# Optimization experiments

Hardware: AMD Instinct MI355X
Metric: run time of the kernel (lower is better)

The kernel has to match this reference:

```python
"""Hybrid parallel-branch decoder layer (Griffin-style gated merge of three token mixers).

Inputs:
  x         (BATCH, SEQ, D_MODEL)  residual stream
  mem       (BATCH, MEM_LEN, D_MODEL) fixed memory tokens
  positions (BATCH, SEQ) int32 absolute positions used by rotary embeddings
  per-layer parameters stacked along a leading DEPTH axis
Output:
  (BATCH, SEQ, D_MODEL)

Per layer: h = RMSNorm(x); one combined input projection of h is partitioned into
  branch A: DSA sparse attention (lightweight ReLU indexer -> top-k key gather) + SiLU gate path
  branch B: multi-head latent attention (low-rank q / kv, decoupled rotary key) + SiLU gate path
  branch M: 4-head cross-attention into the memory tokens + SiLU gate path
  three per-channel sigmoid merge gates (one per branch)
Each branch output * silu(gate path) is projected to D_MODEL, the branches are merged by
their sigmoid gates, and one output projection returns to the residual stream.
"""
import jax, jax.numpy as jnp
from jax import lax
import numpy as np

D_MODEL = 1024
BATCH = 8
SEQ = 2048
DEPTH = 1

MEM_LEN = 256
ROPE_THETA = 500000.0
EPS = 1e-6
NEG = -1e30
Q_BLOCK = 128
N_BRANCH = 3
BRANCH_WIDTH = 512
A_HEADS = 8
A_HEAD_DIM = 64
A_ROT = A_HEAD_DIM // 4
IDX_HEADS = 8
IDX_DIM = 64
TOPK_MAX = 256
B_HEADS = 8
B_NOPE = 64
B_ROPE = 32
B_VDIM = 64
B_QK = B_NOPE + B_ROPE
B_Q_RANK = 384
B_KV_RANK = 256
M_HEADS = 4
M_HEAD_DIM = 128

SPLITS = (
    A_HEADS * A_HEAD_DIM,
    A_HEADS * A_HEAD_DIM,
    A_HEADS * A_HEAD_DIM,
    IDX_HEADS * IDX_DIM,
    IDX_DIM,
    IDX_HEADS,
    BRANCH_WIDTH,
    B_Q_RANK,
    B_KV_RANK,
    B_ROPE,
    BRANCH_WIDTH,
    M_HEADS * M_HEAD_DIM,
    BRANCH_WIDTH,
    N_BRANCH * D_MODEL,
)
D_IN = (4 * A_HEADS * A_HEAD_DIM + IDX_DIM + IDX_HEADS + BRANCH_WIDTH
        + B_Q_RANK + B_KV_RANK + B_ROPE + BRANCH_WIDTH
        + M_HEADS * M_HEAD_DIM + BRANCH_WIDTH + N_BRANCH * D_MODEL)


def rms_norm(x, g):
    xf = x.astype(jnp.float32)
    y = xf * lax.rsqrt(jnp.mean(xf * xf, axis=-1, keepdims=True) + EPS)
    return (y * g.astype(jnp.float32)).astype(x.dtype)


def rope_tables(positions, rot_dim):
    inv_freq = ROPE_THETA ** (-(jnp.arange(0, rot_dim, 2, dtype=jnp.float32) / rot_dim))
    ang = positions.astype(jnp.float32)[..., None] * inv_freq
    return jnp.cos(ang), jnp.sin(ang)


def rotate(x, cos, sin):
    half = x.shape[-1] // 2
    x1 = x[..., :half].astype(jnp.float32)
    x2 = x[..., half:].astype(jnp.float32)
    return jnp.concatenate([x1 * cos - x2 * sin, x2 * cos + x1 * sin], axis=-1).astype(x.dtype)


def partial_rope(x, cos, sin):
    rd = 2 * cos.shape[-1]
    return jnp.concatenate([rotate(x[..., :rd], cos, sin), x[..., rd:]], axis=-1)


def to_blocks(t, nb):
    b = t.shape[0]
    return jnp.moveaxis(t.reshape((b, nb, Q_BLOCK) + t.shape[2:]), 1, 0)


def from_blocks(t):
    t = jnp.moveaxis(t, 0, 1)
    return t.reshape((t.shape[0], t.shape[1] * t.shape[2]) + t.shape[3:])


def dsa_attention(q, k, v, qi, ki, wi):
    """q,k,v (B,S,H,D); qi (B,S,HI,DI); ki (B,S,DI); wi (B,S,HI). Causal top-k sparse attention."""
    b, s, h, d = q.shape
    nb = s // Q_BLOCK
    topk = min(TOPK_MAX, s // 4)
    key_pos = jnp.arange(s)
    ki_f = ki.astype(jnp.float32)
    scale = d ** -0.5

    def one_block(args):
        qb, qib, wib, start = args
        q_pos = start + jnp.arange(Q_BLOCK)
        causal = key_pos[None, :] <= q_pos[:, None]
        dots = jnp.einsum('bqhc,bsc->bhqs', qib.astype(jnp.float32), ki_f) * (IDX_DIM ** -0.5)
        index = jnp.einsum('bhqs,bqh->bqs', jax.nn.relu(dots),
                           wib.astype(jnp.float32) * (IDX_HEADS ** -0.5))
        index = jnp.where(causal[None], index, NEG)
        _, idx = lax.top_k(index, topk)
        valid = idx <= q_pos[None, :, None]
        k_sel = jax.vmap(lambda kb, ib: kb[ib])(k, idx)
        v_sel = jax.vmap(lambda vb, ib: vb[ib])(v, idx)
        sc = jnp.einsum('bqhd,bqkhd->bhqk', qb, k_sel).astype(jnp.float32) * scale
        sc = jnp.where(valid[:, None], sc, NEG)
        p = jax.nn.softmax(sc, axis=-1).astype(v.dtype)
        return jnp.einsum('bhqk,bqkhd->bqhd', p, v_sel)

    starts = jnp.arange(nb) * Q_BLOCK
    out = lax.map(one_block, (to_blocks(q, nb), to_blocks(qi, nb), to_blocks(wi, nb), starts))
    return from_blocks(out)


def causal_attention(q, k, v):
    """Dense causal attention swept over 128-query blocks. q,k (B,S,H,Dq); v (B,S,H,Dv)."""
    b, s, h, dq = q.shape
    nb = s // Q_BLOCK
    key_pos = jnp.arange(s)
    scale = dq ** -0.5

    def one_block(args):
        qb, start = args
        q_pos = start + jnp.arange(Q_BLOCK)
        sc = jnp.einsum('bqhd,bkhd->bhqk', qb, k).astype(jnp.float32) * scale
        sc = jnp.where((key_pos[None, :] <= q_pos[:, None])[None, None], sc, NEG)
        p = jax.nn.softmax(sc, axis=-1).astype(v.dtype)
        return jnp.einsum('bhqk,bkhd->bqhd', p, v)

    starts = jnp.arange(nb) * Q_BLOCK
    return from_blocks(lax.map(one_block, (to_blocks(q, nb), starts)))


def setup_inputs(seed: int = 0) -> dict:
    key = jax.random.key(seed)
    ks = jax.random.split(key, 24)
    f32 = jnp.float32

    def w(k, shape, fan_in):
        return jax.random.normal(k, shape, f32) * (fan_in ** -0.5)

    def gain(k, shape):
        return 1.0 + 0.02 * jax.random.normal(k, shape, f32)

    x = jax.random.normal(ks[0], (BATCH, SEQ, D_MODEL), f32)
    mem = jax.random.normal(ks[1], (BATCH, MEM_LEN, D_MODEL), f32)
    offsets = jax.random.randint(ks[2], (BATCH, 1), 0, 4096, dtype=jnp.int32)
    positions = offsets + jnp.arange(SEQ, dtype=jnp.int32)[None, :]
    return {
        "x": x,
        "mem": mem,
        "positions": positions,
        "g_norm": gain(ks[3], (DEPTH, D_MODEL)),
        "w_in": w(ks[4], (DEPTH, D_MODEL, D_IN), D_MODEL),
        "g_qn_a": gain(ks[5], (DEPTH, A_HEAD_DIM)),
        "g_kn_a": gain(ks[6], (DEPTH, A_HEAD_DIM)),
        "g_cq": gain(ks[7], (DEPTH, B_Q_RANK)),
        "g_ckv": gain(ks[8], (DEPTH, B_KV_RANK)),
        "w_uq": w(ks[9], (DEPTH, B_Q_RANK, B_HEADS * B_QK), B_Q_RANK),
        "w_ukv": w(ks[10], (DEPTH, B_KV_RANK, B_HEADS * (B_NOPE + B_VDIM)), B_KV_RANK),
        "g_qn_b": gain(ks[11], (DEPTH, B_QK)),
        "g_kn_b": gain(ks[12], (DEPTH, B_QK)),
        "g_mem": gain(ks[13], (DEPTH, D_MODEL)),
        "w_mem_kv": w(ks[14], (DEPTH, D_MODEL, 2 * M_HEADS * M_HEAD_DIM), D_MODEL),
        "g_qn_m": gain(ks[15], (DEPTH, M_HEAD_DIM)),
        "g_kn_m": gain(ks[16], (DEPTH, M_HEAD_DIM)),
        "w_branch": w(ks[17], (DEPTH, N_BRANCH, BRANCH_WIDTH, D_MODEL), BRANCH_WIDTH),
        "w_out": w(ks[18], (DEPTH, D_MODEL, D_MODEL), D_MODEL),
    }


def reference(x, mem, positions, g_norm, w_in, g_qn_a, g_kn_a, g_cq, g_ckv, w_uq, w_ukv,
              g_qn_b, g_kn_b, g_mem, w_mem_kv, g_qn_m, g_kn_m, w_branch, w_out):
    b, s, _ = x.shape
    m_len = mem.shape[1]
    cos_a, sin_a = rope_tables(positions, A_ROT)
    cos_b, sin_b = rope_tables(positions, B_ROPE)
    split_at = [int(o) for o in np.cumsum(SPLITS)[:-1]]

    for layer in range(DEPTH):
        h = rms_norm(x, g_norm[layer])
        proj = h @ w_in[layer]
        (q_a, k_a, v_a, q_i, k_i, w_i, z_a, c_q, c_kv, k_rope, z_b, q_m, z_m,
         gate_logits) = jnp.split(proj, split_at, axis=-1)

        q_a = partial_rope(rms_norm(q_a.reshape(b, s, A_HEADS, A_HEAD_DIM), g_qn_a[layer]),
                           cos_a[:, :, None], sin_a[:, :, None])
        k_a = partial_rope(rms_norm(k_a.reshape(b, s, A_HEADS, A_HEAD_DIM), g_kn_a[layer]),
                           cos_a[:, :, None], sin_a[:, :, None])
        v_a = v_a.reshape(b, s, A_HEADS, A_HEAD_DIM)
        q_i = partial_rope(q_i.reshape(b, s, IDX_HEADS, IDX_DIM), cos_a[:, :, None], sin_a[:, :, None])
        k_i = partial_rope(k_i, cos_a, sin_a)
        o_a = dsa_attention(q_a, k_a, v_a, q_i, k_i, w_i)

        q_b = (rms_norm(c_q, g_cq[layer]) @ w_uq[layer]).reshape(b, s, B_HEADS, B_QK)
        kv_b = (rms_norm(c_kv, g_ckv[layer]) @ w_ukv[layer]).reshape(b, s, B_HEADS, B_NOPE + B_VDIM)
        k_nope, v_b = kv_b[..., :B_NOPE], kv_b[..., B_NOPE:]
        k_b = jnp.concatenate(
            [k_nope, jnp.broadcast_to(k_rope[:, :, None, :], (b, s, B_HEADS, B_ROPE))], axis=-1)
        q_b = rms_norm(q_b, g_qn_b[layer])
        k_b = rms_norm(k_b, g_kn_b[layer])
        q_b = jnp.concatenate(
            [q_b[..., :B_NOPE], rotate(q_b[..., B_NOPE:], cos_b[:, :, None], sin_b[:, :, None])], axis=-1)
        k_b = jnp.concatenate(
            [k_b[..., :B_NOPE], rotate(k_b[..., B_NOPE:], cos_b[:, :, None], sin_b[:, :, None])], axis=-1)
        o_b = causal_attention(q_b, k_b, v_b)

        kv_m = (rms_norm(mem, g_mem[layer]) @ w_mem_kv[layer]).reshape(b, m_len, 2, M_HEADS, M_HEAD_DIM)
        k_m = rms_norm(kv_m[:, :, 0], g_kn_m[layer])
        v_m = kv_m[:, :, 1]
        q_m = rms_norm(q_m.reshape(b, s, M_HEADS, M_HEAD_DIM), g_qn_m[layer])
        sc_m = jnp.einsum('bqhd,bmhd->bhqm', q_m, k_m).astype(jnp.float32) * (M_HEAD_DIM ** -0.5)
        p_m = jax.nn.softmax(sc_m, axis=-1).astype(v_m.dtype)
        o_m = jnp.einsum('bhqm,bmhd->bqhd', p_m, v_m)

        ys = jnp.stack([
            o_a.reshape(b, s, BRANCH_WIDTH) * jax.nn.silu(z_a),
            o_b.reshape(b, s, BRANCH_WIDTH) * jax.nn.silu(z_b),
            o_m.reshape(b, s, BRANCH_WIDTH) * jax.nn.silu(z_m),
        ], axis=0)
        branch = jnp.einsum('nbsw,nwd->nbsd', ys, w_branch[layer])
        gates = jax.nn.sigmoid(
            gate_logits.reshape(b, s, N_BRANCH, D_MODEL).astype(jnp.float32)).astype(x.dtype)
        merged = jnp.einsum('bsnd,nbsd->bsd', gates, branch)
        x = x + merged @ w_out[layer]
    return x
```

## Files before the change

### kernel.hip

```cpp
#include <hip/hip_runtime.h>
#include <cstdio>
#include <cstdint>
namespace pg8 {
#define PG8_LAS __attribute__((address_space(3)))
typedef unsigned short bf16_t;
typedef short bf16x8 __attribute__((ext_vector_type(8)));
typedef float f32x4 __attribute__((ext_vector_type(4)));
typedef unsigned u32x4 __attribute__((ext_vector_type(4)));
constexpr int BM = 256, BK = 64, HALF = 128, HTB = HALF * BK * 2  , STAGE_BYTES = 8 * HTB, NXCD = 8, WGM = 8;

__host__ __device__ __forceinline__ int lds_byte(int r, int c) { const int st = (r >> 4) * 2 + (c >> 5), rr = r & 15, cc = c & 31, ob = rr * 64 + cc * 2; return st * 1024 + (ob ^ (((ob >> 9) & 1) << 5)); }
__host__ __device__ __forceinline__ void stage_rc(int b, int& R, int& C) { const int st = b / 1024, sb = b % 1024, swz = sb ^ (((sb >> 9) & 1) << 5); R = (st >> 1) * 16 + swz / 64; C = (st & 1) * 32 + (swz % 64) / 2; }
__host__ __device__ __forceinline__ int perm32(int rho) { const int n = rho >> 4, i = rho & 15; return 8 * (i >> 2) + 4 * n + (i & 3); }

struct Unit { int pm, pn; };
struct Gemm { const bf16_t* A; const bf16_t* Bt; int M, N, K, lda; };

struct StaticOrder {
    int nM, nN, nwg, G, c;
    __host__ __device__ void init(int M, int N, int G_, int c_) { nM = M / BM; nN = N / BM; nwg = nM * nN; G = G_; c = c_; }
    __host__ __device__ bool next(int i, Unit& u) const {
        const long L = (long)i * G + c; if (L >= nwg) return false;
        int wgid = (int)L; { const int q = nwg / NXCD, r = nwg % NXCD, xcd = wgid % NXCD, off = wgid / NXCD; wgid = (xcd < r ? xcd * (q + 1) : r * (q + 1) + (xcd - r) * q) + off; }
        const int nig = WGM * nN, gid = wgid / nig, fm = gid * WGM, gsz = (nM - fm) < WGM ? (nM - fm) : WGM;
// ... 205 lines not shown
constexpr size_t WS_P = 76 * MiB;
constexpr size_t WS_QB = 196 * MiB;
constexpr size_t WS_KVB = 220 * MiB;
constexpr size_t WS_G1 = 196 * MiB;
constexpr size_t WS_END = 256 * MiB;
constexpr size_t DO_VTA = 0;
constexpr size_t DO_VTB = 16 * MiB;
constexpr size_t DO_KB = 32 * MiB;
constexpr size_t DO_G0 = 0;

constexpr int REP_P0 = 1, REP_PH = 1, REP_G1 = 1, REP_G2 = 1, REP_IDX = 1, REP_ATT = 1, REP_G4 = 1, REP_G5 = 1;
constexpr int REP_IDX1 = 1, REP_SEL = 1;
constexpr int ATT_STRIP = 0;
constexpr int EXTRA_SYNCS = 0, REP_TR = 1, DUMMY_POST1 = 0, DUMMY_POST2 = 0;
constexpr int LDS_BYTES = 147456;
constexpr int LDS_SLOT = LDS_BYTES - 64;

__device__ __forceinline__ unsigned pk2(float lo, float hi) { f32x2_t v = {lo, hi}; bf16x2_t b = __builtin_convertvector(v, bf16x2_t); return __builtin_bit_cast(unsigned, b); }
__device__ __forceinline__ float bflo(unsigned w) { return __uint_as_float(w << 16); }
__device__ __forceinline__ float bfhi(unsigned w) { return __uint_as_float(w & 0xffff0000u); }
__device__ __forceinline__ float bf1(bf16 b) { return __uint_as_float(((unsigned)b) << 16); }
#define UNPACK8(W_, V_) do { V_[0] = bflo((W_)[0]); V_[1] = bfhi((W_)[0]); V_[2] = bflo((W_)[1]); V_[3] = bfhi((W_)[1]); V_[4] = bflo((W_)[2]); V_[5] = bfhi((W_)[2]); V_[6] = bflo((W_)[3]); V_[7] = bfhi((W_)[3]); } while (0)
#define PACK8(V_) (v4u){pk2(V_[0], V_[1]), pk2(V_[2], V_[3]), pk2(V_[4], V_[5]), pk2(V_[6], V_[7])}
__device__ __forceinline__ float wave_sum(float v) {
#pragma unroll
    for (int o = 1; o < 64; o <<= 1) v += __shfl_xor(v, o);
    return v;
}
#define LDS_WAIT() asm volatile("s_waitcnt lgkmcnt(0)" ::: "memory")

__device__ __forceinline__ int win_src(int d) {
    if (d < 2120) return d;
    if (d < 2792) return d + 512;
    if (d < 3816) return d + 1024;
    if (d < 3840) return -1;
    if (d < 4352) return d - 3840 + 2120;
    if (d < 4864) return d - 4352 + 3304;
    return d - 4864 + 4840;
}
template <bool REMAP>
__device__ __forceinline__ void transpose_item(const float* W, int K, int N, int Npad, bf16* WT, LAS float* scr, int item, int lane) {
    const int nblk = Npad / 32, kb = item / nblk, nb = item % nblk, k0 = 64 * kb, n0 = 32 * nb;
    const int n4 = 4 * (lane & 7);
    const int nn = REMAP ? win_src(n0 + n4) : n0 + n4; const bool ok = nn >= 0 && nn < N;
#pragma unroll
    for (int i = 0; i < 8; ++i) { const int kk = 8 * i + (lane >> 3);
        f32x4 v = (f32x4){0.f, 0.f, 0.f, 0.f}; if (ok) v = *(const f32x4*)(W + (size_t)(k0 + kk) * N + nn);
        LAS float* d = scr + kk * 33 + n4; d[0] = v[0]; d[1] = v[1]; d[2] = v[2]; d[3] = v[3]; }
    LDS_WAIT(); asm volatile("" ::: "memory");
    const int c = lane & 7;
#pragma unroll
    for (int j = 0; j < 4; ++j) { const int n = (lane >> 3) + 8 * j; const LAS float* s = scr + (8 * c) * 33 + n;
        v4u o; o.x = pk2(s[0 * 33], s[1 * 33]); o.y = pk2(s[2 * 33], s[3 * 33]); o.z = pk2(s[4 * 33], s[5 * 33]); o.w = pk2(s[6 * 33], s[7 * 33]);
        *(v4u*)(WT + (size_t)(n0 + n) * K + k0 + 8 * c) = o; }
    LDS_WAIT(); asm volatile("" ::: "memory");
}
__device__ __forceinline__ void rms_row_1024(const float* xrow, const float* g, bf16* orow, int lane) {
    const f32x4* xr = (const f32x4*)xrow + lane; const f32x4* gr = (const f32x4*)g + lane;
    f32x4 v[4]; float s = 0.f;
#pragma unroll
    for (int j = 0; j < 4; ++j) { v[j] = xr[64 * j]; s += (v[j].x * v[j].x + v[j].y * v[j].y) + (v[j].z * v[j].z + v[j].w * v[j].w); }
    const float rstd = 1.0f / sqrtf(wave_sum(s) * (1.f / 1024.f) + EPS);
    v2u* o8 = (v2u*)orow + lane;
#pragma unroll
    for (int j = 0; j < 4; ++j) { const f32x4 gg = gr[64 * j]; v2u w; w.x = pk2(v[j].x * rstd * gg.x, v[j].y * rstd * gg.y); w.y = pk2(v[j].z * rstd * gg.z, v[j].w * rstd * gg.w); o8[64 * j] = w; }
}

#define ROPE8(v, sub, c8, s8) do { _Pragma("unroll") for (int j_ = 0; j_ < 8; ++j_) { const float pv_ = __shfl_xor(v[j_], 1); \
        const float r0_ = v[j_] * c8[j_] - pv_ * s8[j_], r1_ = v[j_] * c8[j_] + pv_ * s8[j_]; v[j_] = (sub) == 0 ? r0_ : ((sub) == 1 ? r1_ : v[j_]); } } while (0)

__device__ __forceinline__ void post1_row(const bf16* Prow, bf16* Orow, const float* ra, const float (&ga)[8], const float (&gk)[8], const float (&gq)[8], const float (&gc)[8], const float (&gm)[8], float* WIrow, int lane) {
    const int sub = lane & 7;
    const v4u z4 = (v4u){0u, 0u, 0u, 0u};
    const v4u w_qa = *(const v4u*)(Prow + C_QA + 8 * lane);
    const v4u w_ka = *(const v4u*)(Prow + C_KA + 8 * lane);
    const v4u w_qi = *(const v4u*)(Prow + C_QI + 8 * lane);
    const v4u w_qm = *(const v4u*)(Prow + C_QM + 8 * lane);
    v4u w_ki = z4, w_cq = z4, w_ckv = z4; float w_wi = 0.f;
    if (lane < 8) { w_ki = *(const v4u*)(Prow + C_KI + 8 * lane); w_wi = bf1(Prow[C_WI + lane]); }
    if (lane < 48) w_cq = *(const v4u*)(Prow + C_CQ + 8 * lane);
    if (lane < 32) w_ckv = *(const v4u*)(Prow + C_CKV + 8 * lane);
    float c8[8], s8[8];
    { const f32x4 r0 = *(const f32x4*)(ra), r1 = *(const f32x4*)(ra + 4), r2 = *(const f32x4*)(ra + 8), r3 = *(const f32x4*)(ra + 12);
      c8[0] = r0[0]; c8[1] = r0[1]; c8[2] = r0[2]; c8[3] = r0[3]; c8[4] = r1[0]; c8[5] = r1[1]; c8[6] = r1[2]; c8[7] = r1[3];
      s8[0] = r2[0]; s8[1] = r2[1]; s8[2] = r2[2]; s8[3] = r2[3]; s8[4] = r3[0]; s8[5] = r3[1]; s8[6] = r3[2]; s8[7] = r3[3]; }
    { float v[8]; UNPACK8(w_qa, v); float ss = 0.f;
#pragma unroll
      for (int j = 0; j < 8; ++j) ss += v[j] * v[j];
      ss += __shfl_xor(ss, 1); ss += __shfl_xor(ss, 2); ss += __shfl_xor(ss, 4);
      const float rstd = 1.0f / sqrtf(ss * (1.f / 64.f) + EPS);
#pragma unroll
      for (int j = 0; j < 8; ++j) v[j] = v[j] * rstd * ga[j];
      ROPE8(v, sub, c8, s8);
#pragma unroll
      for (int j = 0; j < 8; ++j) v[j] *= SCALE_A;
      *(v4u*)(Orow + C_QA + 8 * lane) = PACK8(v); }
    { float v[8]; UNPACK8(w_ka, v); float ss = 0.f;
#pragma unroll
      for (int j = 0; j < 8; ++j) ss += v[j] * v[j];
      ss += __shfl_xor(ss, 1); ss += __shfl_xor(ss, 2); ss += __shfl_xor(ss, 4);
      const float rstd = 1.0f / sqrtf(ss * (1.f / 64.f) + EPS);
#pragma unroll
      for (int j = 0; j < 8; ++j) v[j] = v[j] * rstd * gk[j];
      ROPE8(v, sub, c8, s8);
      *(v4u*)(Orow + C_KA + 8 * lane) = PACK8(v); }
    { float v[8]; UNPACK8(w_qi, v);
      ROPE8(v, sub, c8, s8);
      *(v4u*)(Orow + C_QI + 8 * lane) = PACK8(v); }
    { float v[8]; UNPACK8(w_ki, v);
      ROPE8(v, sub, c8, s8);
      if (lane < 8) *(v4u*)(Orow + C_KI + 8 * lane) = PACK8(v); }
    if (lane < 8) WIrow[lane] = w_wi * SCALE_I;
    { float v[8]; UNPACK8(w_cq, v); float ss = 0.f;
#pragma unroll
      for (int j = 0; j < 8; ++j) ss += v[j] * v[j];
      ss = wave_sum(ss); const float rstd = 1.0f / sqrtf(ss * (1.f / 384.f) + EPS);
      if (lane < 48) {
#pragma unroll
          for (int j = 0; j < 8; ++j) v[j] = v[j] * rstd * gq[j];
          *(v4u*)(Orow + C_CQ + 8 * lane) = PACK8(v); } }
    { float v[8]; UNPACK8(w_ckv, v); float ss = 0.f;
#pragma unroll
      for (int j = 0; j < 8; ++j) ss += v[j] * v[j];
      ss = wave_sum(ss); const float rstd = 1.0f / sqrtf(ss * (1.f / 256.f) + EPS);
      if (lane < 32) {
#pragma unroll
          for (int j = 0; j < 8; ++j) v[j] = v[j] * rstd * gc[j];
          *(v4u*)(Orow + C_CKV + 8 * lane) = PACK8(v); } }
    { float v[8]; UNPACK8(w_qm, v); float ss = 0.f;
#pragma unroll
      for (int j = 0; j < 8; ++j) ss += v[j] * v[j];
      ss += __shfl_xor(ss, 1); ss += __shfl_xor(ss, 2); ss += __shfl_xor(ss, 4); ss += __shfl_xor(ss, 8);
      const float rstd = 1.0f / sqrtf(ss * (1.f / 128.f) + EPS);
#pragma unroll
      for (int j = 0; j < 8; ++j) v[j] = v[j] * rstd * gm[j] * SCALE_M;
      *(v4u*)(Orow + C_QM + 8 * lane) = PACK8(v); }
}

__device__ __forceinline__ void km_row(bf16* row, const float* gkm, int lane) {
    v4u w = *(const v4u*)(row + 8 * lane); float v[8]; UNPACK8(w, v); float ss = 0.f;
#pragma unroll
    for (int j = 0; j < 8; ++j) ss += v[j] * v[j];
    ss += __shfl_xor(ss, 1); ss += __shfl_xor(ss, 2); ss += __shfl_xor(ss, 4); ss += __shfl_xor(ss, 8);
    const float rstd = 1.0f / sqrtf(ss * (1.f / 128.f) + EPS);
#pragma unroll
    for (int j = 0; j < 8; ++j) v[j] = v[j] * rstd * gkm[8 * (lane & 15) + j];
    *(v4u*)(row + 8 * lane) = PACK8(v);
}

__device__ __forceinline__ void transpose_v(const bf16* src, int pitch, int col0, int hstride, int H, int DV, int S, int nb, bf16* dst, int gw, int NGW, int lane) {
    const int ndq = DV / 64, nsc = S / 64, ntask = nb * H * nsc * ndq;
    for (int task = gw; task < ntask; task += NGW) {
        int x = task; const int dq = x % ndq; x /= ndq; const int sc = x % nsc; x /= nsc; const int h = x % H; const int b = x / H;
        const int s = sc * 64 + lane;
        const bf16* srow = src + (size_t)(b * S + s) * pitch + col0 + h * hstride + dq * 64;
        bf16* drow = dst + ((size_t)((b * H + h) * DV + dq * 64)) * S + s;
        v4u wv[8];
#pragma unroll
        for (int c = 0; c < 8; ++c) wv[c] = *(const v4u*)(srow + 8 * c);
#pragma unroll
        for (int c = 0; c < 8; ++c) { const v4u w = wv[c];
            drow[(size_t)(8 * c + 0) * S] = (bf16)(w.x & 0xffffu); drow[(size_t)(8 * c + 1) * S] = (bf16)(w.x >> 16);
            drow[(size_t)(8 * c + 2) * S] = (bf16)(w.y & 0xffffu); drow[(size_t)(8 * c + 3) * S] = (bf16)(w.y >> 16);
            drow[(size_t)(8 * c + 4) * S] = (bf16)(w.z & 0xffffu); drow[(size_t)(8 * c + 5) * S] = (bf16)(w.z >> 16);
            drow[(size_t)(8 * c + 6) * S] = (bf16)(w.w & 0xffffu); drow[(size_t)(8 * c + 7) * S] = (bf16)(w.w >> 16); }
    }
}

__device__ __forceinline__ void post2_row(const bf16* QBrow, bf16* QOrow, const bf16* KVBrow, const bf16* Prow, bf16* KBrow, const float* rb, const float (&gqv)[12], const float (&gkv)[12], LAS float* scr, int lane) {
    const int hd = lane >> 3, d0 = 12 * (lane & 7);
    float vq[12], vk[12], cc[12], sn[12];
    { const v2u* p = (const v2u*)(QBrow + 12 * lane);
      const v2u w0 = p[0], w1 = p[1], w2 = p[2];
      bf16 kr[12];
#pragma unroll
      for (int e = 0; e < 12; ++e) { const int d = d0 + e; kr[e] = d < 64 ? KVBrow[hd * 128 + d] : Prow[C_KR + d - 64]; }
#pragma unroll
      for (int e = 0; e < 12; ++e) { const int d = d0 + e; const int i = (d - 64) & 15; cc[e] = d < 64 ? 1.f : rb[i]; sn[e] = d < 64 ? 0.f : rb[16 + i]; }
      vq[0] = bflo(w0.x); vq[1] = bfhi(w0.x); vq[2] = bflo(w0.y); vq[3] = bfhi(w0.y); vq[4] = bflo(w1.x); vq[5] = bfhi(w1.x); vq[6] = bflo(w1.y); vq[7] = bfhi(w1.y);
      vq[8] = bflo(w2.x); vq[9] = bfhi(w2.x); vq[10] = bflo(w2.y); vq[11] = bfhi(w2.y);
#pragma unroll
      for (int e = 0; e < 12; ++e) vk[e] = bf1(kr[e]); }
    float sq = 0.f, sk = 0.f;
#pragma unroll
    for (int e = 0; e < 12; ++e) { sq += vq[e] * vq[e]; sk += vk[e] * vk[e]; }
    sq += __shfl_xor(sq, 1); sq += __shfl_xor(sq, 2); sq += __shfl_xor(sq, 4);
    sk += __shfl_xor(sk, 1); sk += __shfl_xor(sk, 2); sk += __shfl_xor(sk, 4);
    const float rq = 1.0f / sqrtf(sq * (1.f / 96.f) + EPS), rk = 1.0f / sqrtf(sk * (1.f / 96.f) + EPS);
#pragma unroll
    for (int e = 0; e < 12; ++e) { vq[e] = vq[e] * rq * gqv[e]; vk[e] = vk[e] * rk * gkv[e]; scr[12 * lane + e] = vq[e]; scr[768 + 12 * lane + e] = vk[e]; }
    LDS_WAIT(); asm volatile("" ::: "memory");
    float oq[12], ok[12];
#pragma unroll
    for (int e = 0; e < 12; ++e) { const int d = d0 + e;
        if (d < 64) { oq[e] = vq[e]; ok[e] = vk[e]; }
        else { const bool first = d < 80; const int off = first ? 16 : -16; const float pq = scr[12 * lane + e + off], pk = scr[768 + 12 * lane + e + off];
               oq[e] = first ? vq[e] * cc[e] - pq * sn[e] : vq[e] * cc[e] + pq * sn[e];
               ok[e] = first ? vk[e] * cc[e] - pk * sn[e] : vk[e] * cc[e] + pk * sn[e]; }
        oq[e] *= SCALE_B; }
    LDS_WAIT(); asm volatile("" ::: "memory");
    v2u* q = (v2u*)(QOrow + 12 * lane); v2u* k = (v2u*)(KBrow + 12 * lane);
#pragma unroll
    for (int i = 0; i < 3; ++i) { v2u w; w.x = pk2(oq[4 * i], oq[4 * i + 1]); w.y = pk2(oq[4 * i + 2], oq[4 * i + 3]); q[i] = w;
                                  v2u u; u.x = pk2(ok[4 * i], ok[4 * i + 1]); u.y = pk2(ok[4 * i + 2], ok[4 * i + 3]); k[i] = u; }
}

__device__ __forceinline__ int next_unit(unsigned* ctr, volatile LAS int* slot) {
    __syncthreads();
    if (threadIdx.x == 0) *slot = (int)atomicAdd(ctr, 1u);
    __syncthreads();
// ... 20 lines not shown
        const int nmine = (ntile - w + 7) >> 3;
        const int ngrp = (nmine + 3) >> 2;
        const bf16* kbase = P + (size_t)(rowbase + n) * PP + C_KI + 8 * g;
        bf16x8 kb[2][4][2];
#define IDX_LOAD(BUF, GRP) do { _Pragma("unroll") for (int j_ = 0; j_ < 4; ++j_) { const int tile_ = w + 8 * (4 * (GRP) + j_); const int tl_ = tile_ < ntile ? tile_ : 0; \
            const bf16* kr_ = kbase + (size_t)(16 * tl_) * PP; kb[BUF][j_][0] = *(const bf16x8*)(kr_); kb[BUF][j_][1] = *(const bf16x8*)(kr_ + 32); } } while (0)
#define IDX_COMP(BUF, GRP) do { _Pragma("unroll") for (int j_ = 0; j_ < 4; ++j_) { const int tile_ = w + 8 * (4 * (GRP) + j_); if (tile_ < ntile) { \
            f32x4 idx_ = (f32x4){0.f, 0.f, 0.f, 0.f}; \
            _Pragma("unroll") for (int h_ = 0; h_ < 8; ++h_) { f32x4 a_ = (f32x4){0.f, 0.f, 0.f, 0.f}; \
                a_ = __builtin_amdgcn_mfma_f32_16x16x32_bf16(kb[BUF][j_][0], qf[h_][0], a_, 0, 0, 0); \
                a_ = __builtin_amdgcn_mfma_f32_16x16x32_bf16(kb[BUF][j_][1], qf[h_][1], a_, 0, 0, 0); \
                _Pragma("unroll") for (int i_ = 0; i_ < 4; ++i_) idx_[i_] = __builtin_fmaf(wq[h_], __builtin_fmaxf(a_[i_], 0.f), idx_[i_]); } \
            { const int k0_ = 16 * tile_ + 4 * g; LAS float* d_ = sc + n * SCP + k0_ + (k0_ >> 5); d_[0] = idx_[0]; d_[1] = idx_[1]; d_[2] = idx_[2]; d_[3] = idx_[3]; } } } } while (0)
        if (ngrp > 0) IDX_LOAD(0, 0);
        for (int gp = 0; gp < ngrp; gp += 2) {
            if (gp + 1 < ngrp) IDX_LOAD(1, gp + 1);
            IDX_COMP(0, gp);
            if (gp + 1 < ngrp) { if (gp + 2 < ngrp) IDX_LOAD(0, gp + 2); IDX_COMP(1, gp + 1); }
        }
#undef IDX_LOAD
#undef IDX_COMP
    }
    __syncthreads();
#pragma unroll 1
    for (int qq2 = 0; qq2 < 2 * REP_SEL; ++qq2) { const int qq = qq2 & 1;
        const int q = 2 * w + qq, t = t0 + q;
        unsigned* mrow = MASK + (size_t)(rowbase + t) * 64;
        const int nv = t - 32 * lane + 1;
        const unsigned valid = nv >= 32 ? 0xffffffffu : (nv <= 0 ? 0u : ((1u << nv) - 1u));
        if (t < 256) { mrow[lane] = valid; continue; }
        unsigned u[32];
        const LAS float* srow = sc + q * SCP + 33 * lane;
#pragma unroll
        for (int r = 0; r < 32; ++r) { const float v = srow[r]; u[r] = ((valid >> r) & 1u) ? ord_key(v) : 0u; }
#pragma unroll
        for (int si = 0; si < 5; ++si) { const int sft = 16 >> si;
            const unsigned msk = si == 0 ? 0x0000ffffu : (si == 1 ? 0x00ff00ffu : (si == 2 ? 0x0f0f0f0fu : (si == 3 ? 0x33333333u : 0x55555555u)));
#pragma unroll
            for (int k = 0; k < 32; ++k) if (!(k & sft)) { const unsigned tt = ((u[k] >> sft) ^ u[k + sft]) & msk; u[k + sft] ^= tt; u[k] ^= tt << sft; } }
        unsigned alive = valid, sel = 0u; int need = 256;
#pragma unroll
        for (int j = 31; j >= 0; --j) {
            const unsigned ones = alive & u[j];
            const unsigned cl = (unsigned)__popc(ones);
            int c = 0;
#pragma unroll
            for (int bt = 0; bt < 6; ++bt) c += __popcll(__ballot((cl >> bt) & 1u)) << bt;
            if (c >= need) { alive = ones; if (c == need) { sel |= ones; need = 0; break; } }
            else { need -= c; sel |= ones; alive &= ~u[j]; }
        }
        if (need > 0) {
            const int cnt = __popc(alive); int inc = cnt;
#pragma unroll
            for (int d = 1; d < 64; d <<= 1) { const int o = __shfl_up(inc, d); if (lane >= d) inc += o; }
            int k = need - (inc - cnt); k = k < 0 ? 0 : (k > cnt ? cnt : k);
            unsigned m = alive;
            for (int i = 0; i < k; ++i) { const unsigned low = m & (0u - m); sel |= low; m ^= low; }
        }
        mrow[lane] = sel;
    }
    __syncthreads();
}

__device__ __forceinline__ int crow(int r, int hi) { return (r & 3) + 8 * (r >> 2) + 4 * hi; }
template <int DQK, int DV, int MODE, int STRIP = 0>
__device__ __forceinline__ void attn_unit(LAS unsigned char* lds, const bf16* Qb, int qpitch, const bf16* Kb, int kpitch, const bf16* VTb, int skv,
                                          const unsigned* maskb, const bf16* Zb, bf16* Ob, int q0) {
    constexpr int TK = 128, KP = DQK + 8, VP = TK + 8;
    LAS bf16* Ks = (LAS bf16*)lds; LAS bf16* Vs = Ks + TK * KP;
    constexpr int CPR = DQK / 8;
    constexpr int NCK = TK * CPR, NCV = DV * (TK / 8);
    constexpr int RK = (NCK + 511) / 512, RV = (NCV + 511) / 512;
    constexpr int NKS = DQK / 16, NMT = DV / 32;
    int tid_ = threadIdx.x; asm volatile("" : "+v"(tid_));
    const int tid = tid_, lane = tid & 63, w = __builtin_amdgcn_readfirstlane(tid >> 6), r = lane & 31, hh = lane >> 5;
    const int NT = MODE == 0 ? skv / TK : (q0 + 256) / TK;
    const int qlo = q0 + 32 * w;
    bf16x8 qf[NKS];
    { const bf16* qrow = Qb + (size_t)(qlo + r) * qpitch + 8 * hh;
#pragma unroll
      for (int ks = 0; ks < NKS; ++ks) qf[ks] = *(const bf16x8*)(qrow + 16 * ks); }
    f32x16 o[NMT];
#pragma unroll
    for (int mt = 0; mt < NMT; ++mt)
#pragma unroll
        for (int i = 0; i < 16; ++i) o[mt][i] = 0.f;
// ... 26 lines not shown
#pragma unroll
        for (int i = 0; i < 16; ++i) { s0[i] = 0.f; s1[i] = 0.f; }
#pragma unroll
        for (int ks = 0; ks < NKS; ++ks) {
            const bf16x8 a0 = *(const LAS bf16x8*)(Kc + r * KP + 16 * ks + 8 * hh);
            const bf16x8 a1 = *(const LAS bf16x8*)(Kc + (32 + r) * KP + 16 * ks + 8 * hh);
            s0 = __builtin_amdgcn_mfma_f32_32x32x16_bf16(a0, qf[ks], s0, 0, 0, 0);
            s1 = __builtin_amdgcn_mfma_f32_32x32x16_bf16(a1, qf[ks], s1, 0, 0, 0);
        }
        if (MODE == 1) {
            if (64 * t64 + 63 > qlo) { const int qg = qlo + r;
#pragma unroll
                for (int i = 0; i < 16; ++i) { const int key = 64 * t64 + crow(i, hh); if (key > qg) s0[i] = NEGF; if (key + 32 > qg) s1[i] = NEGF; } }
        }
        if (MODE == 2) {
#pragma unroll
            for (int i = 0; i < 16; ++i) { const int bit = (i & 3) + 8 * (i >> 2); if (!((mw0 >> bit) & 1u)) s0[i] = NEGF; if (!((mw1 >> bit) & 1u)) s1[i] = NEGF; }
        }
        float mx = s0[0];
#pragma unroll
        for (int i = 1; i < 16; ++i) mx = __builtin_fmaxf(mx, s0[i]);
#pragma unroll
        for (int i = 0; i < 16; ++i) mx = __builtin_fmaxf(mx, s1[i]);
        mx = __builtin_fmaxf(mx, __shfl_xor(mx, 32));
        const float m_new = __builtin_fmaxf(m_run, mx);
        const float alpha = __builtin_amdgcn_exp2f(m_run - m_new);
        m_run = m_new;
        float ls = 0.f;
#pragma unroll
        for (int i = 0; i < 16; ++i) { s0[i] = __builtin_amdgcn_exp2f(s0[i] - m_new); s1[i] = __builtin_amdgcn_exp2f(s1[i] - m_new); ls += s0[i] + s1[i]; }
        l_run = l_run * alpha + ls;
#pragma unroll
        for (int mt = 0; mt < NMT; ++mt)
#pragma unroll
            for (int i = 0; i < 16; ++i) o[mt][i] *= alpha;
        v4u pf[2][2];
#pragma unroll
        for (int s = 0; s < 2; ++s) {
            pf[0][s] = (v4u){pk2(s0[8 * s], s0[8 * s + 1]), pk2(s0[8 * s + 2], s0[8 * s + 3]), pk2(s0[8 * s + 4], s0[8 * s + 5]), pk2(s0[8 * s + 6], s0[8 * s + 7])};
            pf[1][s] = (v4u){pk2(s1[8 * s], s1[8 * s + 1]), pk2(s1[8 * s + 2], s1[8 * s + 3]), pk2(s1[8 * s + 4], s1[8 * s + 5]), pk2(s1[8 * s + 6], s1[8 * s + 7])};
        }
#pragma unroll
        for (int mt = 0; mt < NMT; ++mt)
#pragma unroll
            for (int p = 0; p < 2; ++p)
#pragma unroll
                for (int s = 0; s < 2; ++s) {
                    const LAS bf16* vp = Vc + (32 * mt + r) * VP + 32 * p + 16 * s + 4 * hh;
                    const s16x4 lo = *(const LAS s16x4*)(vp), hi = *(const LAS s16x4*)(vp + 8);
                    const bf16x8 a = (bf16x8){lo[0], lo[1], lo[2], lo[3], hi[0], hi[1], hi[2], hi[3]};
                    o[mt] = __builtin_amdgcn_mfma_f32_32x32x16_bf16(a, __builtin_bit_cast(bf16x8, pf[p][s]), o[mt], 0, 0, 0);
                }
        }
    }
#undef ATT_PREFETCH
    const float l_tot = l_run + __shfl_xor(l_run, 32);
    const float inv = 1.0f / l_tot;
    const size_t row = (size_t)(qlo + r);
#pragma unroll
    for (int mt = 0; mt < NMT; ++mt)
#pragma unroll
        for (int g4 = 0; g4 < 4; ++g4) {
            const int d = 32 * mt + 8 * g4 + 4 * hh;
            float ov[4];
#pragma unroll
            for (int i = 0; i < 4; ++i) ov[i] = o[mt][4 * g4 + i] * inv;
            if (Zb) { const v2u zw = *(const v2u*)(Zb + row * PP + d); const float z[4] = {bflo(zw.x), bfhi(zw.x), bflo(zw.y), bfhi(zw.y)};
#pragma unroll
                for (int i = 0; i < 4; ++i) ov[i] *= z[i] / (1.0f + __expf(-z[i])); }
            v2u ow; ow.x = pk2(ov[0], ov[1]); ow.y = pk2(ov[2], ov[3]);
            *(v2u*)(Ob + row * PP + d) = ow;
        }
}

template <int DQK, int MODE>
__device__ __forceinline__ void attn_unit_pipe(LAS unsigned char* lds, const bf16* Qb, int qpitch, const bf16* Kb, int kpitch, const bf16* VTb, int skv,
                                               const unsigned* maskb, bf16* Ob, int q0) {
    constexpr int DV = 64, KP = DQK + 8, VP = 72, BUFE = 64 * KP + DV * VP;
    constexpr int CPR = DQK / 8, NCK = 64 * CPR, NCV = DV * 8, RK = (NCK + 511) / 512, RV = (NCV + 511) / 512, NKS = DQK / 16, NMT = DV / 32;
// ... 26 lines not shown
#define PL_STAGE(S_, buf_) do { LAS bf16* Kd_ = (LAS bf16*)lds + (buf_) * BUFE; LAS bf16* Vd_ = Kd_ + 64 * KP; \
        _Pragma("unroll") for (int i_ = 0; i_ < RK; ++i_) *(LAS v4u*)(Kd_ + krow[i_] * KP + 8 * kcc[i_]) = kreg[S_][i_]; \
        *(LAS v4u*)(Vd_ + vd * VP + 8 * vcc) = vreg[S_][0]; } while (0)
#define PL_QK(t_, D0_, D1_) do { const LAS bf16* Kc_ = (const LAS bf16*)lds + ((t_) & 3) * BUFE; \
        _Pragma("unroll") for (int i_ = 0; i_ < 16; ++i_) { D0_[i_] = 0.f; D1_[i_] = 0.f; } \
        _Pragma("unroll") for (int ks_ = 0; ks_ < NKS; ++ks_) { \
            const bf16x8 a0_ = *(const LAS bf16x8*)(Kc_ + r * KP + 16 * ks_ + 8 * hh); const bf16x8 a1_ = *(const LAS bf16x8*)(Kc_ + (32 + r) * KP + 16 * ks_ + 8 * hh); \
            D0_ = __builtin_amdgcn_mfma_f32_32x32x16_bf16(a0_, qf[ks_], D0_, 0, 0, 0); D1_ = __builtin_amdgcn_mfma_f32_32x32x16_bf16(a1_, qf[ks_], D1_, 0, 0, 0); } } while (0)
#define PL_PV(t_) do { const LAS bf16* Vc_ = (const LAS bf16*)lds + ((t_) & 3) * BUFE + 64 * KP; \
        _Pragma("unroll") for (int mt_ = 0; mt_ < NMT; ++mt_) _Pragma("unroll") for (int i_ = 0; i_ < 16; ++i_) o[mt_][i_] *= alpha; \
        _Pragma("unroll") for (int mt_ = 0; mt_ < NMT; ++mt_) _Pragma("unroll") for (int p_ = 0; p_ < 2; ++p_) _Pragma("unroll") for (int s_ = 0; s_ < 2; ++s_) { \
            const LAS bf16* vp_ = Vc_ + (32 * mt_ + r) * VP + 32 * p_ + 16 * s_ + 4 * hh; \
            const s16x4 lo_ = *(const LAS s16x4*)(vp_), hi_ = *(const LAS s16x4*)(vp_ + 8); \
            const bf16x8 a_ = (bf16x8){lo_[0], lo_[1], lo_[2], lo_[3], hi_[0], hi_[1], hi_[2], hi_[3]}; \
            o[mt_] = __builtin_amdgcn_mfma_f32_32x32x16_bf16(a_, __builtin_bit_cast(bf16x8, pf[p_][s_]), o[mt_], 0, 0, 0); } } while (0)
#define PL_SOFTMAX(t_, C0_, C1_, MK_, CAUSAL_) do { \
        if (MODE == 2) { const unsigned w0_ = (MK_).x >> (4 * hh), w1_ = (MK_).y >> (4 * hh); \
            _Pragma("unroll") for (int i_ = 0; i_ < 16; ++i_) { const int bit_ = (i_ & 3) + 8 * (i_ >> 2); if (!((w0_ >> bit_) & 1u)) C0_[i_] = NEGF; if (!((w1_ >> bit_) & 1u)) C1_[i_] = NEGF; } } \
        if (CAUSAL_) { const int qg_ = qlo + r; \
            _Pragma("unroll") for (int i_ = 0; i_ < 16; ++i_) { const int key_ = 64 * (t_) + crow(i_, hh); if (key_ > qg_) C0_[i_] = NEGF; if (key_ + 32 > qg_) C1_[i_] = NEGF; } } \
        float mx_ = C0_[0]; \
        _Pragma("unroll") for (int i_ = 1; i_ < 16; ++i_) mx_ = __builtin_fmaxf(mx_, C0_[i_]); \
        _Pragma("unroll") for (int i_ = 0; i_ < 16; ++i_) mx_ = __builtin_fmaxf(mx_, C1_[i_]); \
        mx_ = __builtin_fmaxf(mx_, __shfl_xor(mx_, 32)); \
        const float mn_ = __builtin_fmaxf(m_run, mx_); alpha = __builtin_amdgcn_exp2f(m_run - mn_); m_run = mn_; \
        float ls_ = 0.f; \
        _Pragma("unroll") for (int i_ = 0; i_ < 16; ++i_) { C0_[i_] = __builtin_amdgcn_exp2f(C0_[i_] - mn_); C1_[i_] = __builtin_amdgcn_exp2f(C1_[i_] - mn_); ls_ += C0_[i_] + C1_[i_]; } \
        l_run = l_run * alpha + ls_; \
        _Pragma("unroll") for (int s_ = 0; s_ < 2; ++s_) { \
            pf[0][s_] = (v4u){pk2(C0_[8 * s_], C0_[8 * s_ + 1]), pk2(C0_[8 * s_ + 2], C0_[8 * s_ + 3]), pk2(C0_[8 * s_ + 4], C0_[8 * s_ + 5]), pk2(C0_[8 * s_ + 6], C0_[8 * s_ + 7])}; \
            pf[1][s_] = (v4u){pk2(C1_[8 * s_], C1_[8 * s_ + 1]), pk2(C1_[8 * s_ + 2], C1_[8 * s_ + 3]), pk2(C1_[8 * s_ + 4], C1_[8 * s_ + 5]), pk2(C1_[8 * s_ + 6], C1_[8 * s_ + 7])}; } } while (0)
#define PL_IO(t_, S_) do { PL_STAGE(S_, ((t_) + 2) & 3); PL_LOAD(S_, (t_) + 4); } while (0)
#define PL_STEADY(t_, S_) do { const v2u mk_ = mset[S_]; PL_IO(t_, S_); if (MODE == 2) { asm volatile("" :: "v"(mk_.x), "v"(mk_.y)); } \
        PL_QK((t_) + 1, n0, n1); PL_PV((t_) - 1); PL_SOFTMAX(t_, c0, c1, mk_, false); c0 = n0; c1 = n1; __syncthreads(); } while (0)
#define PL_TAIL(t_, S_) do { const v2u mk_ = mset[S_]; PL_IO(t_, S_); if ((t_) >= 1) PL_PV((t_) - 1); PL_SOFTMAX(t_, c0, c1, mk_, MODE == 1); PL_PV(t_); __syncthreads(); } while (0)
    f32x16 c0, c1, n0, n1; v4u pf[2][2];
    PL_LOAD(0, 0); PL_LOAD(1, 1);
    PL_STAGE(0, 0); PL_STAGE(1, 1);
    PL_LOAD(0, 2); PL_LOAD(1, 3);
    __syncthreads();
    PL_QK(0, c0, c1);
    int t = 0;
    if (NTw >= 2) {
        { const v2u mk_ = mset[0]; PL_IO(0, 0); PL_QK(1, n0, n1); PL_SOFTMAX(0, c0, c1, mk_, false); c0 = n0; c1 = n1; __syncthreads(); }
        for (t = 1; t + 1 < NTw; ) {
            PL_STEADY(t, 1); ++t;
            if (t + 1 < NTw) { PL_STEADY(t, 0); ++t; }
        }
    }
    if (t & 1) PL_TAIL(t, 1); else PL_TAIL(t, 0);
    for (++t; t < NT; ++t) { if (t & 1) PL_IO(t, 1); else PL_IO(t, 0); __syncthreads(); }
#undef PL_LOAD
#undef PL_STAGE
#undef PL_QK
#undef PL_PV
#undef PL_SOFTMAX
#undef PL_IO
#undef PL_STEADY
#undef PL_TAIL
    const float l_tot = l_run + __shfl_xor(l_run, 32);
    const float inv = 1.0f / l_tot;
    const size_t row = (size_t)(qlo + r);
#pragma unroll
    for (int mt = 0; mt < NMT; ++mt)
#pragma unroll
        for (int g4 = 0; g4 < 4; ++g4) {
            const int d = 32 * mt + 8 * g4 + 4 * hh;
            v2u ow; ow.x = pk2(o[mt][4 * g4] * inv, o[mt][4 * g4 + 1] * inv); ow.y = pk2(o[mt][4 * g4 + 2] * inv, o[mt][4 * g4 + 3] * inv);
            *(v2u*)(Ob + row * PP + d) = ow;
        }
}

__device__ __forceinline__ bf16* gate_row(bf16* G0, bf16* G1, size_t row) { return row < 8192 ? G0 + row * 3072 : G1 + (row - 8192) * 3072; }
struct EpiZG {
    static constexpr bool PERM = true, AFTER_DRAIN = false;
    bf16* P; bf16* G0; bf16* G1;
    __device__ __forceinline__ void operator()(const pg8::f32x4 (&acc)[2][2][4][2], const pg8::Unit& u, int wr, int wc, int fr, int fq) const {
        const int row0 = u.pm * 256 + wr * 64 + fr, cl = wc * 32 + 8 * fq;
        const bool isz = u.pn < 4;
        const int ycol = (u.pn < 2 ? C_YA : C_YB) + (u.pn & 1) * 256, gcol = (u.pn - 4) * 256;
#pragma unroll
        for (int ai = 0; ai < 2; ++ai)
#pragma unroll
// ... 313 lines not shown
```

Baseline: 878.8 us.

## Replace shuffle reductions with DPP/permlane ops and interleave two-row top-k selection

Swaps __shfl_xor-based cross-lane reductions (which go through ds_bpermute/LDS) for DPP row operations, readlane and permlane32_swap in the RMS norms, the rope pair swap and the attention softmax max/sum. The top-k selection loop now handles two query rows at once, packing both popcounts into one 32-bit value so a single DPP reduction replaces the 6-ballot count per bit-plane. This is meant to cut LDS-path shuffle latency and halve the reduction work in the selection. In exchange it raises register pressure (two 32-entry key arrays live at once), and the shared loop keeps running until both rows are resolved.

```diff
diff --git a/kernel.hip b/kernel.hip
--- a/kernel.hip
+++ b/kernel.hip
@@ -251,10 +251,13 @@
 __device__ __forceinline__ float bf1(bf16 b) { return __uint_as_float(((unsigned)b) << 16); }
 #define UNPACK8(W_, V_) do { V_[0] = bflo((W_)[0]); V_[1] = bfhi((W_)[0]); V_[2] = bflo((W_)[1]); V_[3] = bfhi((W_)[1]); V_[4] = bflo((W_)[2]); V_[5] = bfhi((W_)[2]); V_[6] = bflo((W_)[3]); V_[7] = bfhi((W_)[3]); } while (0)
 #define PACK8(V_) (v4u){pk2(V_[0], V_[1]), pk2(V_[2], V_[3]), pk2(V_[4], V_[5]), pk2(V_[6], V_[7])}
+template <int CTRL> __device__ __forceinline__ float dpp_f(float v) { return __int_as_float(__builtin_amdgcn_update_dpp(0, __float_as_int(v), CTRL, 0xF, 0xF, false)); }
+#define SUM8(x) do { x += dpp_f<0xB1>(x); x += dpp_f<0x4E>(x); x += dpp_f<0x141>(x); } while (0)
+#define SUM16(x) do { SUM8(x); x += dpp_f<0x140>(x); } while (0)
 __device__ __forceinline__ float wave_sum(float v) {
-#pragma unroll
-    for (int o = 1; o < 64; o <<= 1) v += __shfl_xor(v, o);
-    return v;
+    SUM16(v);
+    return __int_as_float(__builtin_amdgcn_readlane(__float_as_int(v), 0)) + __int_as_float(__builtin_amdgcn_readlane(__float_as_int(v), 16))
+         + __int_as_float(__builtin_amdgcn_readlane(__float_as_int(v), 32)) + __int_as_float(__builtin_amdgcn_readlane(__float_as_int(v), 48));
 }
 #define LDS_WAIT() asm volatile("s_waitcnt lgkmcnt(0)" ::: "memory")
 
@@ -295,7 +298,7 @@
     for (int j = 0; j < 4; ++j) { const f32x4 gg = gr[64 * j]; v2u w; w.x = pk2(v[j].x * rstd * gg.x, v[j].y * rstd * gg.y); w.y = pk2(v[j].z * rstd * gg.z, v[j].w * rstd * gg.w); o8[64 * j] = w; }
 }
 
-#define ROPE8(v, sub, c8, s8) do { _Pragma("unroll") for (int j_ = 0; j_ < 8; ++j_) { const float pv_ = __shfl_xor(v[j_], 1); \
+#define ROPE8(v, sub, c8, s8) do { _Pragma("unroll") for (int j_ = 0; j_ < 8; ++j_) { const float pv_ = dpp_f<0xB1>(v[j_]); \
         const float r0_ = v[j_] * c8[j_] - pv_ * s8[j_], r1_ = v[j_] * c8[j_] + pv_ * s8[j_]; v[j_] = (sub) == 0 ? r0_ : ((sub) == 1 ? r1_ : v[j_]); } } while (0)
 
 __device__ __forceinline__ void post1_row(const bf16* Prow, bf16* Orow, const float* ra, const float (&ga)[8], const float (&gk)[8], const float (&gq)[8], const float (&gc)[8], const float (&gm)[8], float* WIrow, int lane) {
@@ -316,7 +319,7 @@
     { float v[8]; UNPACK8(w_qa, v); float ss = 0.f;
 #pragma unroll
       for (int j = 0; j < 8; ++j) ss += v[j] * v[j];
-      ss += __shfl_xor(ss, 1); ss += __shfl_xor(ss, 2); ss += __shfl_xor(ss, 4);
+      SUM8(ss);
       const float rstd = 1.0f / sqrtf(ss * (1.f / 64.f) + EPS);
 #pragma unroll
       for (int j = 0; j < 8; ++j) v[j] = v[j] * rstd * ga[j];
@@ -327,7 +330,7 @@
     { float v[8]; UNPACK8(w_ka, v); float ss = 0.f;
 #pragma unroll
       for (int j = 0; j < 8; ++j) ss += v[j] * v[j];
-      ss += __shfl_xor(ss, 1); ss += __shfl_xor(ss, 2); ss += __shfl_xor(ss, 4);
+      SUM8(ss);
       const float rstd = 1.0f / sqrtf(ss * (1.f / 64.f) + EPS);
 #pragma unroll
       for (int j = 0; j < 8; ++j) v[j] = v[j] * rstd * gk[j];
@@ -359,7 +362,7 @@
     { float v[8]; UNPACK8(w_qm, v); float ss = 0.f;
 #pragma unroll
       for (int j = 0; j < 8; ++j) ss += v[j] * v[j];
-      ss += __shfl_xor(ss, 1); ss += __shfl_xor(ss, 2); ss += __shfl_xor(ss, 4); ss += __shfl_xor(ss, 8);
+      SUM16(ss);
       const float rstd = 1.0f / sqrtf(ss * (1.f / 128.f) + EPS);
 #pragma unroll
       for (int j = 0; j < 8; ++j) v[j] = v[j] * rstd * gm[j] * SCALE_M;
@@ -370,7 +373,7 @@
     v4u w = *(const v4u*)(row + 8 * lane); float v[8]; UNPACK8(w, v); float ss = 0.f;
 #pragma unroll
     for (int j = 0; j < 8; ++j) ss += v[j] * v[j];
-    ss += __shfl_xor(ss, 1); ss += __shfl_xor(ss, 2); ss += __shfl_xor(ss, 4); ss += __shfl_xor(ss, 8);
+    SUM16(ss);
     const float rstd = 1.0f / sqrtf(ss * (1.f / 128.f) + EPS);
 #pragma unroll
     for (int j = 0; j < 8; ++j) v[j] = v[j] * rstd * gkm[8 * (lane & 15) + j];
@@ -413,8 +416,7 @@
     float sq = 0.f, sk = 0.f;
 #pragma unroll
     for (int e = 0; e < 12; ++e) { sq += vq[e] * vq[e]; sk += vk[e] * vk[e]; }
-    sq += __shfl_xor(sq, 1); sq += __shfl_xor(sq, 2); sq += __shfl_xor(sq, 4);
-    sk += __shfl_xor(sk, 1); sk += __shfl_xor(sk, 2); sk += __shfl_xor(sk, 4);
+    SUM8(sq); SUM8(sk);
     const float rq = 1.0f / sqrtf(sq * (1.f / 96.f) + EPS), rk = 1.0f / sqrtf(sk * (1.f / 96.f) + EPS);
 #pragma unroll
     for (int e = 0; e < 12; ++e) { vq[e] = vq[e] * rq * gqv[e]; vk[e] = vk[e] * rk * gkv[e]; scr[12 * lane + e] = vq[e]; scr[768 + 12 * lane + e] = vk[e]; }
@@ -481,46 +483,65 @@
 #undef IDX_COMP
     }
     __syncthreads();
-#pragma unroll 1
-    for (int qq2 = 0; qq2 < 2 * REP_SEL; ++qq2) { const int qq = qq2 & 1;
-        const int q = 2 * w + qq, t = t0 + q;
-        unsigned* mrow = MASK + (size_t)(rowbase + t) * 64;
-        const int nv = t - 32 * lane + 1;
-        const unsigned valid = nv >= 32 ? 0xffffffffu : (nv <= 0 ? 0u : ((1u << nv) - 1u));
-        if (t < 256) { mrow[lane] = valid; continue; }
-        unsigned u[32];
-        const LAS float* srow = sc + q * SCP + 33 * lane;
-#pragma unroll
-        for (int r = 0; r < 32; ++r) { const float v = srow[r]; u[r] = ((valid >> r) & 1u) ? ord_key(v) : 0u; }
+    for (int rs = 0; rs < REP_SEL; ++rs) {
+        const int ta = t0 + 2 * w, tb2 = ta + 1;
+        unsigned* mra = MASK + (size_t)(rowbase + ta) * 64; unsigned* mrb = mra + 64;
+        const int nva = ta - 32 * lane + 1, nvb = nva + 1;
+        const unsigned valid_a = nva >= 32 ? 0xffffffffu : (nva <= 0 ? 0u : ((1u << nva) - 1u));
+        const unsigned valid_b = nvb >= 32 ? 0xffffffffu : (nvb <= 0 ? 0u : ((1u << nvb) - 1u));
+        if (ta < 256) { mra[lane] = valid_a; mrb[lane] = valid_b; continue; }
+        unsigned ua[32], ub[32];
+        { const LAS float* sra = sc + (2 * w) * SCP + 33 * lane; const LAS float* srb = sra + SCP;
+#pragma unroll
+          for (int r = 0; r < 32; ++r) { const float va = sra[r], vb = srb[r]; ua[r] = ((valid_a >> r) & 1u) ? ord_key(va) : 0u; ub[r] = ((valid_b >> r) & 1u) ? ord_key(vb) : 0u; } }
 #pragma unroll
         for (int si = 0; si < 5; ++si) { const int sft = 16 >> si;
             const unsigned msk = si == 0 ? 0x0000ffffu : (si == 1 ? 0x00ff00ffu : (si == 2 ? 0x0f0f0f0fu : (si == 3 ? 0x33333333u : 0x55555555u)));
 #pragma unroll
-            for (int k = 0; k < 32; ++k) if (!(k & sft)) { const unsigned tt = ((u[k] >> sft) ^ u[k + sft]) & msk; u[k + sft] ^= tt; u[k] ^= tt << sft; } }
-        unsigned alive = valid, sel = 0u; int need = 256;
+            for (int k = 0; k < 32; ++k) if (!(k & sft)) {
+                const unsigned ta_ = ((ua[k] >> sft) ^ ua[k + sft]) & msk; ua[k + sft] ^= ta_; ua[k] ^= ta_ << sft;
+                const unsigned tb_ = ((ub[k] >> sft) ^ ub[k + sft]) & msk; ub[k + sft] ^= tb_; ub[k] ^= tb_ << sft; } }
+        unsigned alive_a = valid_a, sel_a = 0u, alive_b = valid_b, sel_b = 0u; int need_a = 256, need_b = 256; bool run_a = true, run_b = true;
 #pragma unroll
         for (int j = 31; j >= 0; --j) {
-            const unsigned ones = alive & u[j];
-            const unsigned cl = (unsigned)__popc(ones);
-            int c = 0;
-#pragma unroll
-            for (int bt = 0; bt < 6; ++bt) c += __popcll(__ballot((cl >> bt) & 1u)) << bt;
-            if (c >= need) { alive = ones; if (c == need) { sel |= ones; need = 0; break; } }
-            else { need -= c; sel |= ones; alive &= ~u[j]; }
-        }
-        if (need > 0) {
-            const int cnt = __popc(alive); int inc = cnt;
+            const unsigned ones_a = alive_a & ua[j], ones_b = alive_b & ub[j];
+            int v = (int)((unsigned)__popc(ones_a) | ((unsigned)__popc(ones_b) << 16));
+            v += __builtin_amdgcn_update_dpp(0, v, 0xB1, 0xF, 0xF, false);
+            v += __builtin_amdgcn_update_dpp(0, v, 0x4E, 0xF, 0xF, false);
+            v += __builtin_amdgcn_update_dpp(0, v, 0x141, 0xF, 0xF, false);
+            v += __builtin_amdgcn_update_dpp(0, v, 0x140, 0xF, 0xF, false);
+            const unsigned tot = (unsigned)(__builtin_amdgcn_readlane(v, 0) + __builtin_amdgcn_readlane(v, 16) + __builtin_amdgcn_readlane(v, 32) + __builtin_amdgcn_readlane(v, 48));
+            const int ca = (int)(tot & 0xffffu), cb = (int)(tot >> 16);
+            if (run_a) { if (ca >= need_a) { alive_a = ones_a; if (ca == need_a) { sel_a |= ones_a; need_a = 0; run_a = false; } }
+                         else { need_a -= ca; sel_a |= ones_a; alive_a &= ~ua[j]; } }
+            if (run_b) { if (cb >= need_b) { alive_b = ones_b; if (cb == need_b) { sel_b |= ones_b; need_b = 0; run_b = false; } }
+                         else { need_b -= cb; sel_b |= ones_b; alive_b &= ~ub[j]; } }
+            if (!run_a && !run_b) break;
+        }
+        if (need_a > 0) {
+            const int cnt = __popc(alive_a); int inc = cnt;
 #pragma unroll
             for (int d = 1; d < 64; d <<= 1) { const int o = __shfl_up(inc, d); if (lane >= d) inc += o; }
-            int k = need - (inc - cnt); k = k < 0 ? 0 : (k > cnt ? cnt : k);
-            unsigned m = alive;
-            for (int i = 0; i < k; ++i) { const unsigned low = m & (0u - m); sel |= low; m ^= low; }
-        }
-        mrow[lane] = sel;
+            int k = need_a - (inc - cnt); k = k < 0 ? 0 : (k > cnt ? cnt : k);
+            unsigned m = alive_a;
+            for (int i = 0; i < k; ++i) { const unsigned low = m & (0u - m); sel_a |= low; m ^= low; }
+        }
+        if (need_b > 0) {
+            const int cnt = __popc(alive_b); int inc = cnt;
+#pragma unroll
+            for (int d = 1; d < 64; d <<= 1) { const int o = __shfl_up(inc, d); if (lane >= d) inc += o; }
+            int k = need_b - (inc - cnt); k = k < 0 ? 0 : (k > cnt ? cnt : k);
+            unsigned m = alive_b;
+            for (int i = 0; i < k; ++i) { const unsigned low = m & (0u - m); sel_b |= low; m ^= low; }
+        }
+        mra[lane] = sel_a; mrb[lane] = sel_b;
+        (void)tb2;
     }
     __syncthreads();
 }
 
+__device__ __forceinline__ float half_max(float m) { auto rr = __builtin_amdgcn_permlane32_swap(__float_as_uint(m), __float_as_uint(m), false, false); return __builtin_fmaxf(__uint_as_float(rr[0]), __uint_as_float(rr[1])); }
+__device__ __forceinline__ float half_sum(float m) { auto rr = __builtin_amdgcn_permlane32_swap(__float_as_uint(m), __float_as_uint(m), false, false); return __uint_as_float(rr[0]) + __uint_as_float(rr[1]); }
 __device__ __forceinline__ int crow(int r, int hi) { return (r & 3) + 8 * (r >> 2) + 4 * hi; }
 template <int DQK, int DV, int MODE, int STRIP = 0>
 __device__ __forceinline__ void attn_unit(LAS unsigned char* lds, const bf16* Qb, int qpitch, const bf16* Kb, int kpitch, const bf16* VTb, int skv,
@@ -593,7 +614,7 @@
         for (int i = 1; i < 16; ++i) mx = __builtin_fmaxf(mx, s0[i]);
 #pragma unroll
         for (int i = 0; i < 16; ++i) mx = __builtin_fmaxf(mx, s1[i]);
-        mx = __builtin_fmaxf(mx, __shfl_xor(mx, 32));
+        mx = half_max(mx);
         const float m_new = __builtin_fmaxf(m_run, mx);
         const float alpha = __builtin_amdgcn_exp2f(m_run - m_new);
         m_run = m_new;
@@ -625,7 +646,7 @@
         }
     }
 #undef ATT_PREFETCH
-    const float l_tot = l_run + __shfl_xor(l_run, 32);
+    const float l_tot = half_sum(l_run);
     const float inv = 1.0f / l_tot;
     const size_t row = (size_t)(qlo + r);
 #pragma unroll
@@ -698,7 +719,7 @@
         float mx_ = C0_[0]; \
         _Pragma("unroll") for (int i_ = 1; i_ < 16; ++i_) mx_ = __builtin_fmaxf(mx_, C0_[i_]); \
         _Pragma("unroll") for (int i_ = 0; i_ < 16; ++i_) mx_ = __builtin_fmaxf(mx_, C1_[i_]); \
-        mx_ = __builtin_fmaxf(mx_, __shfl_xor(mx_, 32)); \
+        mx_ = half_max(mx_); \
         const float mn_ = __builtin_fmaxf(m_run, mx_); alpha = __builtin_amdgcn_exp2f(m_run - mn_); m_run = mn_; \
         float ls_ = 0.f; \
         _Pragma("unroll") for (int i_ = 0; i_ < 16; ++i_) { C0_[i_] = __builtin_amdgcn_exp2f(C0_[i_] - mn_); C1_[i_] = __builtin_amdgcn_exp2f(C1_[i_] - mn_); ls_ += C0_[i_] + C1_[i_]; } \
@@ -734,7 +755,7 @@
 #undef PL_IO
 #undef PL_STEADY
 #undef PL_TAIL
-    const float l_tot = l_run + __shfl_xor(l_run, 32);
+    const float l_tot = half_sum(l_run);
     const float inv = 1.0f / l_tot;
     const size_t row = (size_t)(qlo + r);
 #pragma unroll
```

Result: no change. 864.2 us (-1.7%).
